# Kernel tuning notes

Measured on AMD Instinct MI355X. Metric: run time of the kernel, lower is better.

The kernel has to match this reference:

```python
import math
import jax, jax.numpy as jnp
from jax import lax

D_MODEL = 1024
BATCH = 2
SEQ = 8192
DEPTH = 2

CHUNK = 64
Q_BLOCK = 128
ROPE_THETA = 500000.0
EPS = 1e-6

GLA_HEADS = 4
GLA_KEY_DIM = D_MODEL // 2
GLA_VAL_DIM = D_MODEL
GLA_DK = GLA_KEY_DIM // GLA_HEADS
GLA_DV = GLA_VAL_DIM // GLA_HEADS
GLA_LOW_RANK = 16
GLA_GATE_NORMALIZER = 16.0

SSM_D_INNER = 2 * D_MODEL
SSM_HEAD_DIM = 64
SSM_HEADS = SSM_D_INNER // SSM_HEAD_DIM
SSM_GROUPS = 4
SSM_HEADS_PER_GROUP = SSM_HEADS // SSM_GROUPS
SSM_STATE = 128
SSM_CONV_W = 4
SSM_BC_WIDTH = SSM_GROUPS * SSM_STATE
SSM_CONV_DIM = SSM_D_INNER + 2 * SSM_BC_WIDTH

DIFF_HEADS = 8
DIFF_HEAD_DIM = 64
DIFF_V_DIM = 2 * DIFF_HEAD_DIM
DIFF_QK_WIDTH = DIFF_HEADS * 2 * DIFF_HEAD_DIM
DIFF_V_WIDTH = DIFF_HEADS * DIFF_V_DIM
ROT_DIM = DIFF_HEAD_DIM // 4
DIFF_SUBLN_EPS = 1e-5

N_BRANCHES = 3
D_FF = 4 * D_MODEL

IN_SPLITS = (GLA_KEY_DIM, GLA_KEY_DIM, GLA_VAL_DIM, GLA_LOW_RANK, GLA_VAL_DIM,
             SSM_D_INNER, SSM_CONV_DIM, SSM_HEADS,
             DIFF_QK_WIDTH, DIFF_QK_WIDTH, DIFF_V_WIDTH,
             N_BRANCHES * D_MODEL)
IN_COLS = (GLA_KEY_DIM + GLA_KEY_DIM + GLA_VAL_DIM + GLA_LOW_RANK + GLA_VAL_DIM
           + SSM_D_INNER + SSM_CONV_DIM + SSM_HEADS
           + DIFF_QK_WIDTH + DIFF_QK_WIDTH + DIFF_V_WIDTH + N_BRANCHES * D_MODEL)


F32 = jnp.float32


def _rms(x, eps=EPS):
    xf = x.astype(F32)
    return xf * lax.rsqrt(jnp.mean(xf * xf, axis=-1, keepdims=True) + eps)


def rmsnorm(x, g):
    return (_rms(x) * g.astype(F32)).astype(x.dtype)


def _split_points():
    pts = []
    acc = 0
    for s in IN_SPLITS[:-1]:
        acc += s
        pts.append(acc)
    return pts


def segsum(t):
    T = t.shape[-1]
    tr = jnp.broadcast_to(t[..., :, None], t.shape + (T,))
    strict = jnp.tril(jnp.ones((T, T), bool), -1)
    cs = jnp.cumsum(jnp.where(strict, tr, 0.0), axis=-2)
    return jnp.where(jnp.tril(jnp.ones((T, T), bool)), cs, -jnp.inf)


def gla_mixer(q, k, v, gk_low, g_out, w_gk2, b_gk, norm_g):
    bsz, s_len, _ = q.shape
    nc = s_len // CHUNK
    gk = jax.nn.log_sigmoid(gk_low.astype(F32) @ w_gk2.astype(F32) + b_gk.astype(F32)) / GLA_GATE_NORMALIZER

    def to_chunks(t, d):
        return t.astype(F32).reshape(bsz, nc, CHUNK, GLA_HEADS, d).transpose(1, 0, 3, 2, 4)

    qc = to_chunks(q, GLA_DK) * (GLA_DK ** -0.5)
    kc = to_chunks(k, GLA_DK)
    vc = to_chunks(v, GLA_DV)
    bc = jnp.cumsum(to_chunks(gk, GLA_DK), axis=-2)
    causal = jnp.tril(jnp.ones((CHUNK, CHUNK), bool))

    def step(state, inp):
        qi, ki, vi, bi = inp
        o_inter = jnp.einsum('bhcd,bhde->bhce', qi * jnp.exp(bi), state)
        rel = bi[:, :, :, None, :] - bi[:, :, None, :, :]
        decay = jnp.exp(jnp.where(causal[:, :, None], rel, -jnp.inf))
        scores = jnp.einsum('bhid,bhjd,bhijd->bhij', qi, ki, decay)
        o = o_inter + jnp.einsum('bhij,bhje->bhie', scores, vi)
        b_last = bi[:, :, -1:, :]
        state = state * jnp.exp(b_last)[:, :, 0, :, None] + jnp.einsum(
            'bhcd,bhce->bhde', ki * jnp.exp(b_last - bi), vi)
        return state, o

    s0 = jnp.zeros((bsz, GLA_HEADS, GLA_DK, GLA_DV), F32)
    _, o = lax.scan(step, s0, (qc, kc, vc, bc))
    o = o.transpose(1, 0, 3, 2, 4).reshape(bsz, s_len, GLA_HEADS, GLA_DV)
    g = g_out.astype(F32).reshape(bsz, s_len, GLA_HEADS, GLA_DV)
    o = _rms(o) * norm_g.astype(F32) * jax.nn.silu(g)
    return o.reshape(bsz, s_len, GLA_VAL_DIM).astype(q.dtype)


def ssd_mixer(z, xbc, dt_raw, conv_w, conv_b, dt_bias, a_log, d_skip, norm_g):
    bsz, s_len, _ = z.shape
    nc = s_len // CHUNK
    G, R, P, N = SSM_GROUPS, SSM_HEADS_PER_GROUP, SSM_HEAD_DIM, SSM_STATE
    xp = jnp.pad(xbc.astype(F32), ((0, 0), (SSM_CONV_W - 1, 0), (0, 0)))
    conv = conv_b.astype(F32)
    for i in range(SSM_CONV_W):
        conv = conv + xp[:, i:i + s_len, :] * conv_w[i].astype(F32)
    xbc = jax.nn.silu(conv)
    xs = xbc[..., :SSM_D_INNER]
    bm = xbc[..., SSM_D_INNER:SSM_D_INNER + SSM_BC_WIDTH]
    cm = xbc[..., SSM_D_INNER + SSM_BC_WIDTH:]
    dt = jax.nn.softplus(dt_raw.astype(F32) + dt_bias.astype(F32))
    a = -jnp.exp(a_log.astype(F32))

    x_c = xs.reshape(bsz, nc, CHUNK, G, R, P)
    dtc = dt.reshape(bsz, nc, CHUNK, G, R)
    xdt = x_c * dtc[..., None]
    bc = bm.reshape(bsz, nc, CHUNK, G, N)
    cc = cm.reshape(bsz, nc, CHUNK, G, N)
    da = (dtc * a.reshape(G, R)).transpose(0, 3, 4, 1, 2)
    a_cum = jnp.cumsum(da, axis=-1)

    lmat = jnp.exp(segsum(da))
    y_diag = jnp.einsum('bclgn,bcsgn,bgrcls,bcsgrp->bclgrp', cc, bc, lmat, xdt)
    decay_states = jnp.exp(a_cum[..., -1:] - a_cum)
    states = jnp.einsum('bclgn,bgrcl,bclgrp->bcgrpn', bc, decay_states, xdt)
    states = jnp.concatenate([jnp.zeros_like(states[:, :1]), states], axis=1)
    chunk_decay = jnp.exp(segsum(jnp.pad(a_cum[..., -1], ((0, 0), (0, 0), (0, 0), (1, 0)))))
    states = jnp.einsum('bgrzc,bcgrpn->bzgrpn', chunk_decay, states)[:, :-1]
    y_off = jnp.einsum('bclgn,bcgrpn,bgrcl->bclgrp', cc, states, jnp.exp(a_cum))
    y = y_diag + y_off + x_c * d_skip.astype(F32).reshape(G, R)[:, :, None]
    y = y.reshape(bsz, s_len, SSM_D_INNER) * jax.nn.silu(z.astype(F32))
    y = _rms(y.reshape(bsz, s_len, G, SSM_D_INNER // G)).reshape(bsz, s_len, SSM_D_INNER)
    return (y * norm_g.astype(F32)).astype(z.dtype)


def partial_rope(t, cos, sin):
    half = ROT_DIM // 2
    t1 = t[..., :half]
    t2 = t[..., half:ROT_DIM]
    return jnp.concatenate([t1 * cos - t2 * sin, t2 * cos + t1 * sin, t[..., ROT_DIM:]], axis=-1)


def diff_mixer(q, k, v, positions, lq1, lk1, lq2, lk2, norm_g, lambda_init):
    bsz, s_len, _ = q.shape
    nb = s_len // Q_BLOCK
    q = q.astype(F32).reshape(bsz, s_len, DIFF_HEADS, 2, DIFF_HEAD_DIM)
    k = k.astype(F32).reshape(bsz, s_len, DIFF_HEADS, 2, DIFF_HEAD_DIM)
    v = v.astype(F32).reshape(bsz, s_len, DIFF_HEADS, DIFF_V_DIM)
    inv_freq = ROPE_THETA ** (-jnp.arange(0, ROT_DIM, 2, dtype=F32) / ROT_DIM)
    ang = positions.astype(F32)[..., None] * inv_freq
    cos = jnp.cos(ang)[:, :, None, None, :]
    sin = jnp.sin(ang)[:, :, None, None, :]
    q = partial_rope(q, cos, sin)
    k = partial_rope(k, cos, sin)
    lam = (jnp.exp(jnp.sum(lq1.astype(F32) * lk1.astype(F32)))
           - jnp.exp(jnp.sum(lq2.astype(F32) * lk2.astype(F32))) + lambda_init)

    qb = q.reshape(bsz, nb, Q_BLOCK, DIFF_HEADS, 2, DIFF_HEAD_DIM).transpose(1, 0, 3, 4, 2, 5)
    kt = k.transpose(0, 2, 3, 1, 4)
    vt = v.transpose(0, 2, 1, 3)
    key_chunk = jnp.arange(s_len) // CHUNK
    scale = DIFF_HEAD_DIM ** -0.5

    def attend(args):
        q_blk, blk = args
        q_chunk = (blk * Q_BLOCK + jnp.arange(Q_BLOCK)) // CHUNK
        allowed = key_chunk[None, :] <= q_chunk[:, None]
        s = jnp.einsum('bhtqd,bhtkd->bhtqk', q_blk, kt) * scale
        p = jax.nn.softmax(jnp.where(allowed, s, -jnp.inf), axis=-1)
        w = p[:, :, 0] - lam * p[:, :, 1]
        return jnp.einsum('bhqk,bhkd->bhqd', w, vt)

    o = lax.map(attend, (qb, jnp.arange(nb)))
    o = o.transpose(1, 0, 3, 2, 4).reshape(bsz, s_len, DIFF_HEADS, DIFF_V_DIM)
    o = _rms(o, DIFF_SUBLN_EPS) * norm_g.astype(F32) * (1.0 - lambda_init)
    return o.reshape(bsz, s_len, DIFF_V_WIDTH).astype(positions.dtype if False else jnp.result_type(norm_g))


def setup_inputs(seed: int = 0) -> dict:
    key = jax.random.key(seed)
    ks = jax.random.split(key, 32)

    def nrm(k, shape, scale):
        return jax.random.normal(k, shape, F32) * scale

    x = jax.random.normal(ks[0], (BATCH, SEQ, D_MODEL), F32)
    offset = jax.random.randint(ks[1], (BATCH,), 0, 4096, dtype=jnp.int32)
    positions = offset[:, None] + jnp.arange(SEQ, dtype=jnp.int32)[None, :]
    dt = jnp.exp(jax.random.uniform(ks[10], (DEPTH, SSM_HEADS), F32, math.log(1e-3), math.log(1e-1)))
    return {
        'x': x,
        'positions': positions,
        'norm_mix_g': 1.0 + nrm(ks[2], (DEPTH, D_MODEL), 0.01),
        'w_in': nrm(ks[3], (DEPTH, D_MODEL, IN_COLS), D_MODEL ** -0.5),
        'b_gate': nrm(ks[4], (DEPTH, N_BRANCHES * D_MODEL), 0.01),
        'gla_w_gk2': nrm(ks[5], (DEPTH, GLA_LOW_RANK, GLA_KEY_DIM), GLA_LOW_RANK ** -0.5),
        'gla_b_gk': nrm(ks[6], (DEPTH, GLA_KEY_DIM), 0.01),
        'gla_norm_g': 1.0 + nrm(ks[7], (DEPTH, GLA_DV), 0.01),
        'ssm_conv_w': nrm(ks[8], (DEPTH, SSM_CONV_W, SSM_CONV_DIM), SSM_CONV_W ** -0.5),
        'ssm_conv_b': nrm(ks[9], (DEPTH, SSM_CONV_DIM), 0.01),
        'ssm_dt_bias': dt + jnp.log(-jnp.expm1(-dt)),
        'ssm_a_log': jnp.log(jax.random.uniform(ks[11], (DEPTH, SSM_HEADS), F32, 1.0, 16.0)),
        'ssm_d': 1.0 + nrm(ks[12], (DEPTH, SSM_HEADS), 0.01),
        'ssm_norm_g': 1.0 + nrm(ks[13], (DEPTH, SSM_D_INNER), 0.01),
        'diff_lq1': nrm(ks[14], (DEPTH, DIFF_HEAD_DIM), 0.1),
        'diff_lk1': nrm(ks[15], (DEPTH, DIFF_HEAD_DIM), 0.1),
        'diff_lq2': nrm(ks[16], (DEPTH, DIFF_HEAD_DIM), 0.1),
        'diff_lk2': nrm(ks[17], (DEPTH, DIFF_HEAD_DIM), 0.1),
        'diff_norm_g': 1.0 + nrm(ks[18], (DEPTH, DIFF_V_DIM), 0.01),
        'w_br_gla': nrm(ks[19], (DEPTH, GLA_VAL_DIM, D_MODEL), GLA_VAL_DIM ** -0.5),
        'w_br_ssm': nrm(ks[20], (DEPTH, SSM_D_INNER, D_MODEL), SSM_D_INNER ** -0.5),
        'w_br_diff': nrm(ks[21], (DEPTH, DIFF_V_WIDTH, D_MODEL), DIFF_V_WIDTH ** -0.5),
        'w_out': nrm(ks[22], (DEPTH, D_MODEL, D_MODEL), D_MODEL ** -0.5),
        'norm_mlp_g': 1.0 + nrm(ks[23], (DEPTH, D_MODEL), 0.01),
        'w_mlp_up': nrm(ks[24], (DEPTH, D_MODEL, D_FF), D_MODEL ** -0.5),
        'w_mlp_down': nrm(ks[25], (DEPTH, D_FF, D_MODEL), D_FF ** -0.5),
        'norm_final_g': 1.0 + nrm(ks[26], (D_MODEL,), 0.01),
    }


# ... rest of the reference not shown
```

## Files before the change

### kernel.hip

```cpp
#include <hip/hip_runtime.h>
#include <hip/hip_cooperative_groups.h>
#include <cstdio>
#include <cstdint>
namespace cg = cooperative_groups;

#define LAS __attribute__((address_space(3)))
#define DI __device__ __forceinline__
typedef unsigned short bf16_t;
typedef short bf16x8 __attribute__((ext_vector_type(8)));
typedef short s16x4 __attribute__((ext_vector_type(4)));
typedef float f32x4 __attribute__((ext_vector_type(4)));
typedef float f32x16 __attribute__((ext_vector_type(16)));
typedef unsigned u32x4 __attribute__((ext_vector_type(4)));
typedef unsigned u32x2 __attribute__((ext_vector_type(2)));
typedef float f32x2_t __attribute__((ext_vector_type(2)));
typedef __bf16 bf16x2_t __attribute__((ext_vector_type(2)));

DI unsigned pk2(float lo, float hi) { f32x2_t v = {lo, hi}; bf16x2_t b = __builtin_convertvector(v, bf16x2_t); return __builtin_bit_cast(unsigned, b); }
DI bf16_t f2bf(float f) { return (bf16_t)(pk2(f, 0.f) & 0xffffu); }
DI float bf2f(unsigned b) { return __uint_as_float(b << 16); }
DI float bflo(unsigned w) { return __uint_as_float(w << 16); }
DI float bfhi(unsigned w) { return __uint_as_float(w & 0xffff0000u); }
DI f32x4 mfma16(bf16x8 a, bf16x8 b, f32x4 c) { return __builtin_amdgcn_mfma_f32_16x16x32_bf16(a, b, c, 0, 0, 0); }
DI f32x16 mfma32(bf16x8 a, bf16x8 b, f32x16 c) { return __builtin_amdgcn_mfma_f32_32x32x16_bf16(a, b, c, 0, 0, 0); }
// ... 197 lines not shown
struct EpiRes {
    const float* xold; float* xnew; bf16_t* xb; float* rowsq;
    DI void operator()(const Acc& acc, const pg8::Unit& u, int wr, int wc, int fr, int fq) const {
        f32x4 xo[2][4];
#define RES_LOAD(r, buf) do { const int row_ = u.pm * 256 + ((r) >> 2) * 128 + wr * 64 + ((r) & 3) * 16 + fr; _Pragma("unroll") for (int c_ = 0; c_ < 4; ++c_) \
            xo[buf][c_] = *(const f32x4*)(xold + (size_t)row_ * 1024 + u.pn * 256 + (c_ >> 1) * 128 + wc * 32 + fq * 8 + (c_ & 1) * 4); } while (0)
        RES_LOAD(0, 0);
#pragma unroll
        for (int r = 0; r < 8; ++r) { const int cur = r & 1;
            if (r < 7) RES_LOAD(r + 1, cur ^ 1);
            asm volatile("" ::: "memory");
            const int row = u.pm * 256 + (r >> 2) * 128 + wr * 64 + (r & 3) * 16 + fr; float ss = 0.f;
#pragma unroll
            for (int c = 0; c < 4; ++c) { const size_t o = (size_t)row * 1024 + u.pn * 256 + (c >> 1) * 128 + wc * 32 + fq * 8 + (c & 1) * 4;
                const f32x4 v = acc[r >> 2][c >> 1][r & 3][c & 1] + xo[cur][c]; *(f32x4*)(xnew + o) = v;
                u32x2 w; w.x = pk2(v[0], v[1]); w.y = pk2(v[2], v[3]); *(u32x2*)(xb + o) = w;
                ss += v[0] * v[0] + v[1] * v[1] + v[2] * v[2] + v[3] * v[3]; }
            ss += __shfl_xor(ss, 16); ss += __shfl_xor(ss, 32);
            if (fq == 0) atomicAdd(rowsq + row, ss); }
#undef RES_LOAD
    }
};
struct EpiUp {
    bf16_t* h; const float* rowsq;
    DI void operator()(const Acc& acc, const pg8::Unit& u, int wr, int wc, int fr, int fq) const {
        float rs[2][4];
        EPI_ROWS( rs[ai][m] = rsqrtf(rowsq[row] * (1.f / 1024.f) + EPS); )
        asm volatile("" ::: "memory");
        EPI_ROWS( EPI_COLS( const f32x4 v = acc[ai][bj][m][n] * rs[ai][m];
            f32x4 r; r[0] = fmaxf(v[0], 0.f); r[1] = fmaxf(v[1], 0.f); r[2] = fmaxf(v[2], 0.f); r[3] = fmaxf(v[3], 0.f); r = r * r;
            u32x2 w; w.x = pk2(r[0], r[1]); w.y = pk2(r[2], r[3]); *(u32x2*)(h + (size_t)row * 4096 + u.pn * 256 + ct) = w; ) )
    }
};

DI int colmap(int kind, int n) {
    if (kind == 1) {
        if (n < 2048) return n;
        if (n < 3072) return 2064 + (n - 2048);
        if (n < 4096) return 11312 + (n - 3072);
        if (n < 5120) return 8240 + (n - 4096);
        if (n < 6144) return 9264 + (n - 5120);
        if (n < 7168) return 10288 + (n - 6144);
        if (n < 8192) return 13360 + (n - 7168);
        const int i = n - 8192; if (i < 16) return 2048 + i; if (i < 48) return 8208 + (i - 16); return -1;
    }
    if (kind == 2) {
        if (n < 2048) return 3088 + n;
        if (n < 5120) return 5136 + (n - 2048);
        return 12336 + (n - 5120);
    }
    return n;
}
DI void tr_item(const float* W, int ldw, int K, bf16_t* WT, const float* kscale, int kind, int kb, int nb, LAS float* scr, int lane) {
    const int k0 = 64 * kb, n0 = 32 * nb; const int sc = colmap(kind, n0 + (lane & 31));
#pragma unroll 8
    for (int i = 0; i < 32; ++i) { const int kk = 2 * i + (lane >> 5); float v = 0.f; if (sc >= 0) { v = W[(size_t)(k0 + kk) * ldw + sc]; if (kscale) v *= kscale[k0 + kk]; } scr[kk * 33 + (lane & 31)] = v; }
    asm volatile("s_waitcnt lgkmcnt(0)" ::: "memory");
    const int c = lane & 7;
#pragma unroll
    for (int j = 0; j < 4; ++j) { const int n = (lane >> 3) + 8 * j; const LAS float* s = scr + (8 * c) * 33 + n;
        u32x4 o; o.x = pk2(s[0 * 33], s[1 * 33]); o.y = pk2(s[2 * 33], s[3 * 33]); o.z = pk2(s[4 * 33], s[5 * 33]); o.w = pk2(s[6 * 33], s[7 * 33]);
        *(u32x4*)(WT + (size_t)(n0 + n) * K + k0 + 8 * c) = o; }
    asm volatile("s_waitcnt lgkmcnt(0)" ::: "memory");
}
DI float wave_sum(float v) {
#pragma unroll
    for (int o = 1; o < 64; o <<= 1) v += __shfl_xor(v, o);
    return v;
}
DI void phase_prep(const Params& p, int l, LAS unsigned char* lds) {
    const int tid = opaque_tid(), lane = tid & 63, wave = __builtin_amdgcn_readfirstlane(tid >> 6);
    const int gw = blockIdx.x * 8 + wave, NGW = gridDim.x * 8;
    LAS float* scr = (LAS float*)(lds + wave * 8704);
    unsigned char* ws = p.ws; bf16_t* wt = (bf16_t*)(ws + WS_WT);
    const float* w_in = p.in[3] + (size_t)l * 1024 * INC;
    constexpr int I0 = 16 * 264, I1 = 16 * 192, I2 = 16 * 32, I3 = 32 * 32, I4 = 16 * 32, I5 = 16 * 32, I6 = 16 * 128, I7 = 64 * 32;
    constexpr int NIT = I0 + I1 + I2 + I3 + I4 + I5 + I6 + I7;
    for (int it = gw; it < NIT; it += NGW) {
        int r = it;
        if (r < I0) { tr_item(w_in, INC, 1024, (bf16_t*)((char*)wt + WT_GD), p.in[2] + l * 1024, 1, r / 264, r % 264, scr, lane); continue; } r -= I0;
        if (r < I1) { tr_item(w_in, INC, 1024, (bf16_t*)((char*)wt + WT_S), p.in[2] + l * 1024, 2, r / 192, r % 192, scr, lane); continue; } r -= I1;
        if (r < I2) { tr_item(p.in[19] + (size_t)l * 1024 * 1024, 1024, 1024, (bf16_t*)((char*)wt + WT_GLA), nullptr, 0, r / 32, r % 32, scr, lane); continue; } r -= I2;
        if (r < I3) { tr_item(p.in[20] + (size_t)l * 2048 * 1024, 1024, 2048, (bf16_t*)((char*)wt + WT_SSM), p.in[13] + l * 2048, 0, r / 32, r % 32, scr, lane); continue; } r -= I3;
        if (r < I4) { tr_item(p.in[21] + (size_t)l * 1024 * 1024, 1024, 1024, (bf16_t*)((char*)wt + WT_DIFF), nullptr, 0, r / 32, r % 32, scr, lane); continue; } r -= I4;
        if (r < I5) { tr_item(p.in[22] + (size_t)l * 1024 * 1024, 1024, 1024, (bf16_t*)((char*)wt + WT_OUT), nullptr, 0, r / 32, r % 32, scr, lane); continue; } r -= I5;
        if (r < I6) { tr_item(p.in[24] + (size_t)l * 1024 * 4096, 4096, 1024, (bf16_t*)((char*)wt + WT_UP), p.in[23] + l * 1024, 0, r / 128, r % 128, scr, lane); continue; } r -= I6;
        tr_item(p.in[25] + (size_t)l * 4096 * 1024, 1024, 4096, (bf16_t*)((char*)wt + WT_DOWN), nullptr, 0, r / 32, r % 32, scr, lane);
    }
    const int gt = blockIdx.x * 512 + tid, NT_ = gridDim.x * 512;
    float* ssq = (float*)(ws + WS_SSQ);
    for (int i = gt; i < T * 4; i += NT_) ssq[i] = 0.f;
    if (l == 0) {
        float* rowsq = (float*)(ws + WS_ROWSQ);
        for (int i = gt; i < 4 * T; i += NT_) rowsq[T + i] = 0.f;
        bf16_t* xb = (bf16_t*)(ws + WS_XB); const float* x = p.in[0];
        for (int m = gw; m < T; m += NGW) {
            const f32x4* xr = (const f32x4*)(x + (size_t)m * 1024) + lane; float s = 0.f;
            u32x2* o = (u32x2*)(xb + (size_t)m * 1024) + lane;
#pragma unroll
            for (int j = 0; j < 4; ++j) { const f32x4 v = xr[64 * j]; s += v[0] * v[0] + v[1] * v[1] + v[2] * v[2] + v[3] * v[3]; u32x2 w; w.x = pk2(v[0], v[1]); w.y = pk2(v[2], v[3]); o[64 * j] = w; }
            s = wave_sum(s); if (lane == 0) rowsq[m] = s;
        }
    }
}

DI void rope_pass(const Params& p) {
    const int* pos = (const int*)p.in[1];
    bf16_t* Qd = (bf16_t*)(p.ws + WS_R + 4 * BLK); bf16_t* Kd = (bf16_t*)(p.ws + WS_R + 5 * BLK);
    const double cf[8] = {0.15915494309189535, 0.03086376340470123, 0.005985185712713705, 0.001160663641240061, 0.00022507907903927653, 4.364795279280289e-05, 8.464330808241401e-06, 1.6414262627950345e-06};
    const int gt = blockIdx.x * 512 + opaque_tid(), NTH = gridDim.x * 512;
    for (int it = gt; it < T * 32; it += NTH) {
        const int t = it >> 5, w = it & 31; bf16_t* base = ((w & 16) ? Kd : Qd) + (size_t)t * 1024 + (w & 15) * 64;
        const double ps = (double)pos[t];
        u32x4 a = *(u32x4*)base, b = *(u32x4*)(base + 8);
        float t1[8], t2[8];
#pragma unroll
        for (int i = 0; i < 4; ++i) { t1[2 * i] = bflo(a[i]); t1[2 * i + 1] = bfhi(a[i]); t2[2 * i] = bflo(b[i]); t2[2 * i + 1] = bfhi(b[i]); }
        float o1[8], o2[8];
#pragma unroll
        for (int i = 0; i < 8; ++i) { double rv = ps * cf[i]; rv -= floor(rv); const float fr = (float)rv; const float sn = __builtin_amdgcn_sinf(fr), cs = __builtin_amdgcn_cosf(fr);
            o1[i] = t1[i] * cs - t2[i] * sn; o2[i] = t2[i] * cs + t1[i] * sn; }
#pragma unroll
        for (int i = 0; i < 4; ++i) { a[i] = pk2(o1[2 * i], o1[2 * i + 1]); b[i] = pk2(o2[2 * i], o2[2 * i + 1]); }
        *(u32x4*)base = a; *(u32x4*)(base + 8) = b;
    }
}

template <int KS> DI f32x4 mm16(f32x4 acc, const LAS unsigned char* A, int lda_b, const LAS unsigned char* B, int ldb_b, int lane) {
    const int r = lane & 15, q = lane >> 4;
    const LAS unsigned char* ap = A + r * lda_b + q * 16; const LAS unsigned char* bp = B + r * ldb_b + q * 16;
#pragma unroll
    for (int s = 0; s < KS; ++s) acc = mfma16(*(const LAS bf16x8*)(ap + s * 64), *(const LAS bf16x8*)(bp + s * 64), acc);
    return acc;
}
DI float logsigmoidf_(float x) { return fminf(x, 0.f) - __logf(1.f + __expf(-fabsf(x))); }

constexpr int G_GKL = 0, G_QTOT = 4096, G_BLAST = 6144, G_PART = 6656, G_QT = 8704, G_KT = 26112, G_KHT = 43520, G_VT = 61952, G_P = 98816;
template <int MODE> DI void gla_unit(const Params& p, int l, int un, LAS unsigned char* lds) {
    const int tid = opaque_tid(), lane = tid & 63, w = __builtin_amdgcn_readfirstlane(tid >> 6), r16 = lane & 15, quad = lane >> 4;
    const int sc = un >> 2, h = un & 3, tok0 = sc * 256;
    unsigned char* ws = p.ws;
    const bf16_t* QK = (const bf16_t*)(ws + WS_R); const bf16_t* Vg = (const bf16_t*)(ws + WS_R + BLK); bf16_t* Gg = (bf16_t*)(ws + WS_R + 2 * BLK);
    const float* small = (const float*)(ws + WS_SMALL);
    float* states = (float*)(ws + WS_STG) + (size_t)un * 32768;
    const int d = tid & 127, qr = tid >> 7;
    float wk[16];
#pragma unroll
    for (int r = 0; r < 16; ++r) wk[r] = p.in[5][(size_t)l * 16 * 512 + r * 512 + h * 128 + d];
    const float bk = p.in[6][l * 512 + h * 128 + d];
    f32x4 S[8][2];
    if (MODE == 3) {
#pragma unroll
        for (int mb = 0; mb < 8; ++mb)
#pragma unroll
            for (int nb = 0; nb < 2; ++nb) S[mb][nb] = *(const f32x4*)(states + ((size_t)(w * 16 + mb * 2 + nb) * 64 + lane) * 4);
    } else {
#pragma unroll
        for (int mb = 0; mb < 8; ++mb)
#pragma unroll
            for (int nb = 0; nb < 2; ++nb) S[mb][nb] = (f32x4){0.f, 0.f, 0.f, 0.f};
    }
    float ng[2] = {0.f, 0.f};
    if (MODE == 3) { ng[0] = p.in[7][l * 256 + 32 * w + r16]; ng[1] = p.in[7][l * 256 + 32 * w + 16 + r16]; }
    float dtot = 1.f;
    for (int j = 0; j < 4; ++j) {
        const int t0 = tok0 + 64 * j;
        if (tid < 256) { const int row = tid >> 2, c4 = (tid & 3) * 4; *(LAS f32x4*)(lds + G_GKL + (row * 16 + c4) * 4) = *(const f32x4*)(small + (size_t)(t0 + row) * 64 + c4); }
        if (tid < 64) ((LAS float*)(lds + G_PART))[tid] = 0.f;
        __syncthreads();
        float c[16]; float run = 0.f;
#pragma unroll
        for (int i = 0; i < 16; ++i) { const LAS f32x4* gr = (const LAS f32x4*)(lds + G_GKL) + (qr * 16 + i) * 4; float x = bk;
#pragma unroll
            for (int r = 0; r < 4; ++r) { const f32x4 g4 = gr[r]; x += g4[0] * wk[4 * r] + g4[1] * wk[4 * r + 1] + g4[2] * wk[4 * r + 2] + g4[3] * wk[4 * r + 3]; }
            run += logsigmoidf_(x) * (1.f / 16.f); c[i] = run; }
        ((LAS float*)(lds + G_QTOT))[qr * 128 + d] = run;
        __syncthreads();
// ... 470 lines not shown
        for (int kk = 0; kk < 2; ++kk) {
            const float h0 = i0[kk * 64 + lane], h1 = i1[kk * 64 + lane];
#pragma unroll
            for (int k = 0; k < 64; ++k) { const float wv = wp[(size_t)(kk * 64 + k) * ldw];
                a0 += __uint_as_float(__builtin_amdgcn_readlane(__float_as_uint(h0), k)) * wv; a1 += __uint_as_float(__builtin_amdgcn_readlane(__float_as_uint(h1), k)) * wv; }
        }
        if (ok) { atomicAdd(out + col, a0); atomicAdd(out + ldo + col, a1); }
    }
}
DI void side_init(const Params& p) {
    const int tid = opaque_tid(), lane = tid & 63, wave = __builtin_amdgcn_readfirstlane(tid >> 6);
    const int gt = blockIdx.x * 512 + tid, NTH = gridDim.x * 512, gw = blockIdx.x * 8 + wave, NGW = gridDim.x * 8;
    float* z = (float*)(p.ws + SB_PROJ);
    for (int i = gt; i < (int)((SB_END - SB_PROJ) / 4); i += NTH) z[i] = 0.f;
    float* hn = (float*)(p.ws + SB_HN);
    for (int r = gw; r < 128; r += NGW) { const int row = (r >> 6) * SEQ + (r & 63);
        const f32x4* xr = (const f32x4*)(p.in[0] + (size_t)row * 1024) + lane; f32x4 v[4]; float s2 = 0.f;
#pragma unroll
        for (int j = 0; j < 4; ++j) { v[j] = xr[64 * j]; s2 += v[j][0] * v[j][0] + v[j][1] * v[j][1] + v[j][2] * v[j][2] + v[j][3] * v[j][3]; }
        const float rs = rsqrtf(wave_sum(s2) * (1.f / 1024.f) + EPS);
#pragma unroll
        for (int j = 0; j < 4; ++j) { const f32x4 g = *((const f32x4*)p.in[2] + lane + 64 * j); *((f32x4*)(hn + (size_t)r * 1024) + lane + 64 * j) = v[j] * rs * g; } }
}
DI void side_kv(const Params& p) {
    const int tid = opaque_tid(), lane = tid & 63, wave = __builtin_amdgcn_readfirstlane(tid >> 6);
    const int gw = blockIdx.x * 8 + wave, NGW = gridDim.x * 8;
    const float* hn = (const float*)(p.ws + SB_HN); float* kv = (float*)(p.ws + SB_KV);
    for (int job = gw; job < 4096; job += NGW) {
        const int strip = job & 31, grp = (job >> 5) & 15, kq = job >> 9, col = strip * 64 + lane;
        const float* wp = p.in[3] + (size_t)(kq * 128) * INC + 9264 + col; const float* hp = hn + (size_t)(grp * 8) * 1024 + kq * 128;
        float a[8];
#pragma unroll
        for (int t = 0; t < 8; ++t) a[t] = 0.f;
        for (int kk = 0; kk < 2; ++kk) {
            float h[8];
#pragma unroll
            for (int t = 0; t < 8; ++t) h[t] = hp[t * 1024 + kk * 64 + lane];
#pragma unroll 16
            for (int k = 0; k < 64; ++k) { const float wv = wp[(size_t)(kk * 64 + k) * INC];
#pragma unroll
                for (int t = 0; t < 8; ++t) a[t] += __uint_as_float(__builtin_amdgcn_readlane(__float_as_uint(h[t]), k)) * wv; }
        }
#pragma unroll
        for (int t = 0; t < 8; ++t) atomicAdd(kv + (size_t)(grp * 8 + t) * 2048 + col, a[t]);
    }
}
DI void rope_cs(int pos, int i, float& cs, float& sn) {
    const double cf[8] = {0.15915494309189535, 0.03086376340470123, 0.005985185712713705, 0.001160663641240061, 0.00022507907903927653, 4.364795279280289e-05, 8.464330808241401e-06, 1.6414262627950345e-06};
    double c = cf[0];
#pragma unroll
    for (int q = 1; q < 8; ++q) c = (i == q) ? cf[q] : c;
    double rv = (double)pos * c; rv -= floor(rv); const float fr = (float)rv; sn = __builtin_amdgcn_sinf(fr); cs = __builtin_amdgcn_cosf(fr);
}
DI void side_mixers(const Params& p, int b, LAS unsigned char* lds) {
    const int tid = opaque_tid();
    const float* P = (const float*)(p.ws + SB_PROJ) + b * 14384; float* Y = (float*)(p.ws + SB_Y) + b * 4096; float* KV = (float*)(p.ws + SB_KV) + (size_t)b * 64 * 2048;
    LAS float* cx = (LAS float*)lds; LAS float* ypre = cx + 3072; LAS float* lg = ypre + 2048; LAS float* pr = lg + 1024; LAS float* red = pr + 1024; LAS float* qr = red + 64;
    const int* pos = (const int*)p.in[1] + b * SEQ;
    __syncthreads();
    if (tid < 4) { float qk = 0.f, vv = 0.f; for (int d = 0; d < 128; ++d) qk += P[tid * 128 + d] * P[512 + tid * 128 + d]; for (int d = 0; d < 256; ++d) { const float v = P[1024 + tid * 256 + d]; vv += v * v; }
        red[tid] = qk * 0.08838834764831845f; red[4 + tid] = vv * (1.f / 256.f); }
    for (int c = tid; c < 3072; c += 512) cx[c] = siluf_(p.in[9][c] + p.in[8][3 * 3072 + c] * P[5136 + c]);
    if (tid < 32) red[8 + tid] = softplusf_(P[8208 + tid] + p.in[10][tid]);
    __syncthreads();
    for (int i = tid; i < 1024; i += 512) { const int h = i >> 8; const float p00 = red[h], o = p00 * P[1024 + i];
        Y[i] = o * rsqrtf(p00 * p00 * red[4 + h] + EPS) * p.in[7][i & 255] * siluf_(P[2064 + i]); }
    if (tid < 4) { float cb = 0.f; for (int n = 0; n < 128; ++n) cb += cx[2560 + tid * 128 + n] * cx[2048 + tid * 128 + n]; red[40 + tid] = cb; }
    __syncthreads();
    for (int i = tid; i < 2048; i += 512) { const int head = i >> 6; ypre[i] = (red[40 + (head >> 3)] * red[8 + head] + p.in[12][head]) * cx[i] * siluf_(P[3088 + i]); }
    __syncthreads();
    if (tid < 4) { float ss = 0.f; for (int i = 0; i < 512; ++i) ss += ypre[tid * 512 + i] * ypre[tid * 512 + i]; red[44 + tid] = rsqrtf(ss * (1.f / 512.f) + EPS); }
    __syncthreads();
    for (int i = tid; i < 2048; i += 512) Y[1024 + i] = ypre[i] * red[44 + (i >> 9)] * p.in[13][i];
    for (int i = tid; i < 1024; i += 512) { const int d = i & 63; float v = P[8240 + i];
        if (d < 16) { float cs, sn; rope_cs(pos[0], d & 7, cs, sn); const float o = (d < 8) ? P[8240 + i + 8] : P[8240 + i - 8]; v = (d < 8) ? v * cs - o * sn : v * cs + o * sn; }
        qr[i] = v; }
    for (int it = tid; it < 8192; it += 512) { const int j = it >> 7, hs = (it >> 3) & 15, d = it & 7; float cs, sn; rope_cs(pos[j], d, cs, sn);
        float* kp = KV + (size_t)j * 2048 + hs * 64 + d; const float k1 = kp[0], k2 = kp[8]; kp[0] = k1 * cs - k2 * sn; kp[8] = k2 * cs + k1 * sn; }
    __threadfence_block();
    __syncthreads();
    for (int i = tid; i < 1024; i += 512) { const int hs = i >> 6, j = i & 63; const float* kp = KV + (size_t)j * 2048 + hs * 64; float sacc = 0.f;
        for (int d = 0; d < 64; ++d) sacc += qr[hs * 64 + d] * kp[d];
        lg[i] = sacc * 0.125f; }
    __syncthreads();
    if (tid < 16) { float m = -1e30f; for (int j = 0; j < 64; ++j) m = fmaxf(m, lg[tid * 64 + j]); float sum = 0.f; for (int j = 0; j < 64; ++j) { const float e = expf(lg[tid * 64 + j] - m); pr[tid * 64 + j] = e; sum += e; }
        const float inv = 1.f / sum; for (int j = 0; j < 64; ++j) pr[tid * 64 + j] *= inv; }
    __syncthreads();
    float d1 = 0.f, d2 = 0.f;
    for (int i = 0; i < 64; ++i) { d1 += p.in[14][i] * p.in[15][i]; d2 += p.in[16][i] * p.in[17][i]; }
    const float lam = expf(d1) - expf(d2) + 0.2f;
    for (int i = tid; i < 1024; i += 512) { const int h = i >> 7; float o = 0.f;
        for (int j = 0; j < 64; ++j) o += (pr[(2 * h) * 64 + j] - lam * pr[(2 * h + 1) * 64 + j]) * KV[(size_t)j * 2048 + 1024 + i];
        ypre[i] = o; }
    __syncthreads();
    if (tid < 8) { float ss = 0.f; for (int i = 0; i < 128; ++i) ss += ypre[tid * 128 + i] * ypre[tid * 128 + i]; red[48 + tid] = rsqrtf(ss * (1.f / 128.f) + 1e-5f) * 0.8f; }
    __syncthreads();
    for (int i = tid; i < 1024; i += 512) Y[3072 + i] = ypre[i] * red[48 + (i >> 7)] * p.in[18][i & 127];
    float* G = (float*)(p.ws + SB_GATE) + b * 3072;
    for (int i = tid; i < 3072; i += 512) G[i] = sigmoidf_(P[11312 + i] + p.in[4][i]);
    __syncthreads();
}
DI void side_glue(const Params& p, int step, int b, LAS unsigned char* lds) {
    const int tid = opaque_tid(); unsigned char* ws = p.ws; LAS float* red = (LAS float*)lds;
    if (step == 4) {
        const float* G = (const float*)(ws + SB_GATE) + b * 3072; const float* BR = (const float*)(ws + SB_BR) + b * 3072;
        for (int c = tid; c < 1024; c += 512) { ((float*)(ws + SB_MIX))[b * 1024 + c] = G[c] * BR[c] + G[1024 + c] * BR[1024 + c] + G[2048 + c] * BR[2048 + c];
            ((float*)(ws + SB_XM))[b * 1024 + c] = p.in[0][(size_t)b * SEQ * 1024 + c]; }
    } else if (step == 6 || step == 100) {
        const float* src = (const float*)(ws + (step == 6 ? SB_XM : SB_X1)) + b * 1024; float* dst = (float*)(ws + (step == 6 ? SB_H2 : SB_HN1)) + b * 1024;
        const float* g = step == 6 ? p.in[23] : p.in[2] + 1024;
        __syncthreads();
        float s2 = 0.f; for (int c = tid; c < 1024; c += 512) s2 += src[c] * src[c];
        s2 = wave_sum(s2); if ((tid & 63) == 0) red[tid >> 6] = s2;
        __syncthreads();
        float tot = 0.f; for (int w = 0; w < 8; ++w) tot += red[w];
        const float rs = rsqrtf(tot * (1.f / 1024.f) + EPS);
        for (int c = tid; c < 1024; c += 512) dst[c] = src[c] * rs * g[c];
        if (step == 100) { const size_t row = (size_t)b * SEQ; bf16_t* xb = (bf16_t*)(ws + WS_XB);
            for (int c = tid; c < 1024; c += 512) { p.out[row * 1024 + c] = src[c]; xb[row * 1024 + c] = f2bf(src[c]); }
            if (tid == 0) ((float*)(ws + WS_ROWSQ))[2 * T + row] = tot; }
        __syncthreads();
    } else if (step == 8) {
        const float* up = (const float*)(ws + SB_UP) + b * 4096; float* hh = (float*)(ws + SB_HH) + b * 4096;
        for (int c = tid; c < 4096; c += 512) { const float r = fmaxf(up[c], 0.f); hh[c] = r * r; }
        for (int c = tid; c < 1024; c += 512) ((float*)(ws + SB_X1))[b * 1024 + c] = ((const float*)(ws + SB_XM))[b * 1024 + c];
    }
}
DI void side_phase(const Params& p, int l, int k, LAS unsigned char* lds) {
    unsigned char* ws = p.ws; const int bid = blockIdx.x;
    if (l == 0) {
        if (k == 0) side_init(p);
        else if (k == 1) { gemv2((float*)(ws + SB_PROJ), 14384, (const float*)(ws + SB_HN), 64 * 1024, p.in[3], INC, 1024, INC, 128); side_kv(p); }
        else if (k == 2) { if (bid < 2) side_mixers(p, bid, lds); }
        else if (k == 3) { float* br = (float*)(ws + SB_BR); const float* y = (const float*)(ws + SB_Y);
            gemv2(br, 3072, y, 4096, p.in[19], 1024, 1024, 1024, 128); gemv2(br + 1024, 3072, y + 1024, 4096, p.in[20], 1024, 2048, 1024, 128); gemv2(br + 2048, 3072, y + 3072, 4096, p.in[21], 1024, 1024, 1024, 128); }
        else if (k == 4) { if (bid < 2) side_glue(p, 4, bid, lds); }
        else if (k == 5) gemv2((float*)(ws + SB_XM), 1024, (const float*)(ws + SB_MIX), 1024, p.in[22], 1024, 1024, 1024, 128);
        else if (k == 6) { if (bid < 2) side_glue(p, 6, bid, lds); }
        else if (k == 7) gemv2((float*)(ws + SB_UP), 4096, (const float*)(ws + SB_H2), 1024, p.in[24], 4096, 1024, 4096, 128);
        else if (k == 8) { if (bid < 2) side_glue(p, 8, bid, lds); }
        else if (k == 9) gemv2((float*)(ws + SB_X1), 1024, (const float*)(ws + SB_HH), 4096, p.in[25], 1024, 4096, 1024, 128);
    } else {
        if (k == 0) { if (bid < 2) side_glue(p, 100, bid, lds); }
        else if (k == 1) gemv2((float*)(ws + SB_QK1), 1024, (const float*)(ws + SB_HN1), 1024, p.in[3] + (size_t)1024 * INC, INC, 1024, 1024, 128);
    }
}


DI void grid_bar(unsigned* ctr, unsigned target) {
    asm volatile("s_waitcnt vmcnt(0)" ::: "memory");
    __syncthreads();
    if (threadIdx.x == 0) {
        __builtin_amdgcn_fence(__ATOMIC_RELEASE, "agent");
        asm volatile("s_waitcnt vmcnt(0)" ::: "memory");
        __hip_atomic_fetch_add(ctr, 1u, __ATOMIC_RELAXED, __HIP_MEMORY_SCOPE_AGENT);
        while (__hip_atomic_load(ctr, __ATOMIC_RELAXED, __HIP_MEMORY_SCOPE_AGENT) < target) __builtin_amdgcn_s_sleep(8);
        __builtin_amdgcn_fence(__ATOMIC_ACQUIRE, "agent");
        asm volatile("s_waitcnt vmcnt(0)" ::: "memory");
    }
    __syncthreads();
}

constexpr int NPHASE = 31, PPL = 15;
#ifndef PH_MASK
#define PH_MASK 0xFFFFFFFFu
#endif
#define EN(k_) ((PH_MASK >> (k_)) & 1u)
constexpr int LDS_BYTES = 147456;
template <bool COOP> __global__ void __launch_bounds__(512, 2) mk(Params p) {
    extern __shared__ __attribute__((aligned(16))) unsigned char lds_raw[];
    LAS unsigned char* lds = (LAS unsigned char*)lds_raw;
    unsigned char* ws = p.ws;
    float* rowsq = (float*)(ws + WS_ROWSQ);
    bf16_t* xb = (bf16_t*)(ws + WS_XB); bf16_t* mixb = (bf16_t*)(ws + WS_MIXB); bf16_t* R = (bf16_t*)(ws + WS_R);
    const unsigned char* wt = ws + WS_WT;
    const int G = gridDim.x, bid = blockIdx.x;
    const int vcu = (G % 8 == 0) ? (bid % 8) * (G / 8) + bid / 8 : bid;
    for (int ph = p.ph_lo; ph < p.ph_hi; ++ph) {
        if (ph == 30) { final_norm(p); }
        else {
            const int l = ph / PPL, k = ph % PPL;
            if (EN(0) && k == 0) phase_prep(p, l, lds);
            else if (k == 1 || k == 6) {
                const bool gd = (k == 1);
                pg8::Gemm g{xb, (const bf16_t*)(wt + (gd ? WT_GD : WT_S)), T, gd ? 8448 : 6144, 1024, 1024, 1024};
                pg8::StaticOrder S; S.init(T, g.N, G, bid);
                EpiIn E{R, rowsq + (2 * l) * T, (float*)(ws + WS_SMALL), gd ? 32 : -1, gd ? 3 : 5, gd ? 7 : -1,
                        p.in[4] + l * 3072 + (gd ? 0 : 1024), p.in[4] + l * 3072 + 2048};
                pg8::gemm_phase(lds, g, S, E);
            }
            else if (EN(2) && k == 2) { rope_pass(p); for (int un = vcu; un < 256; un += G) gla_unit<1>(p, l, un, lds); }
            else if (EN(3) && k == 3) { gla_scan(p); attn_phase(p, l, lds, vcu); }
            else if (EN(4) && k == 4) { for (int un = vcu; un < 256; un += G) gla_unit<3>(p, l, un, lds); }
            else if (k == 5 || k == 11) {
                const int nrun = (k == 5) ? 2 : 4;
                for (int r = 0; r < nrun; ++r) {
                    pg8::Gemm g; EpiMix E;
                    if (k == 5) {
                        g = pg8::Gemm{R + (size_t)(r == 0 ? 2 : 4) * (BLK / 2), (const bf16_t*)(wt + (r == 0 ? WT_GLA : WT_DIFF)), T, 1024, 1024, 1024, 1024};
                        E = EpiMix{mixb, R + (size_t)(r == 0 ? 3 : 7) * (BLK / 2), nullptr, 0, r == 0 ? 1 : 0};
                    } else {
                        g = pg8::Gemm{R + (size_t)(r >> 1) * (BLK / 2) + (r & 1) * 512, (const bf16_t*)(wt + WT_SSM) + r * 512, T, 1024, 512, 1024, 2048};
                        E = EpiMix{mixb, R + (size_t)5 * (BLK / 2), (const float*)(ws + WS_SSQ), r, 0};
                    }
                    pg8::StaticOrder S; S.init(T, 1024, G, bid);
                    pg8::gemm_phase(lds, g, S, E);
                }
            }
            else if (k == 7) { conv_bc(p, l); }
            else if (k == 8) { for (int un = vcu; un < 2048; un += G) ssd_local(p, l, un, lds); }
            else if (k == 9) { ssd_scan(p); }
            else if (k == 10) { for (int un = vcu; un < 2048; un += G) ssd_unit<3>(p, l, un, lds); }
            else if (k == 12 || k == 14) {
                const bool dn = (k == 14);
                pg8::Gemm g{dn ? R : mixb, (const bf16_t*)(wt + (dn ? WT_DOWN : WT_OUT)), T, 1024, dn ? 4096 : 1024, dn ? 4096 : 1024, dn ? 4096 : 1024};
                pg8::StaticOrder S; S.init(T, 1024, G, bid);
                EpiRes E{(l == 0 && !dn) ? p.in[0] : p.out, p.out, xb, rowsq + (2 * l + (dn ? 2 : 1)) * T};
                pg8::gemm_phase(lds, g, S, E);
            }
            else if (k == 13) {
                pg8::Gemm g{xb, (const bf16_t*)(wt + WT_UP), T, 4096, 1024, 1024, 1024};
                pg8::StaticOrder S; S.init(T, 4096, G, bid);
                EpiUp E{R, rowsq + (2 * l + 1) * T};
                pg8::gemm_phase(lds, g, S, E);
            }
        }
        if (ph < 30) side_phase(p, ph / PPL, ph % PPL, lds);
        if (COOP) { if (ph + 1 < p.ph_hi) { if (ph == p.ph_lo) cg::this_grid().sync(); else grid_bar((unsigned*)(ws + WS_BAR), (unsigned)(ph - p.ph_lo) * (unsigned)gridDim.x); } }
    }
}

extern "C" void kernel_launch(void* const* d_in, const int* in_sizes, int n_in, void* d_out, int out_size, void* d_ws, size_t ws_size, hipStream_t stream) {
    static int grid = 0;
    if (grid == 0) {
        if (n_in != 27 || out_size != T * 1024 || ws_size < WS_END) { fprintf(stderr, "kernel_launch: unexpected shapes/ws (n_in %d out %d ws %zu need %zu)\n", n_in, out_size, ws_size, (size_t)WS_END); grid = -1; return; }
        int dev = 0, cus = 0, per_cu = 0;
        (void)hipGetDevice(&dev); (void)hipDeviceGetAttribute(&cus, hipDeviceAttributeMultiprocessorCount, dev);
        (void)hipFuncSetAttribute((const void*)mk<true>, hipFuncAttributeMaxDynamicSharedMemorySize, LDS_BYTES);
        (void)hipOccupancyMaxActiveBlocksPerMultiprocessor(&per_cu, (const void*)mk<true>, 512, LDS_BYTES);
        if (per_cu < 1) fprintf(stderr, "kernel_launch: occupancy query says %d blocks/CU\n", per_cu);
        (void)hipGetLastError();
        grid = cus;
    }
    if (grid < 0) return;
    Params p{};
    for (int i = 0; i < 27; ++i) p.in[i] = (const float*)d_in[i];
    p.out = (float*)d_out; p.ws = (unsigned char*)d_ws;
    p.ph_lo = 0; p.ph_hi = NPHASE;
    (void)hipMemsetAsync((unsigned char*)d_ws + WS_BAR, 0, 256, stream);
    void* args[] = {&p};
    hipError_t e = hipLaunchCooperativeKernel((const void*)mk<true>, dim3(grid), dim3(512), args, LDS_BYTES, stream);
    if (e != hipSuccess) fprintf(stderr, "cooperative launch failed: %s (grid %d)\n", hipGetErrorString(e), grid);
}
```

Measured before the change: 5.742 ms.

## Add hierarchical per-XCD grid barrier and parallelize small side-mixer reductions

Replaces the flat atomic grid barrier with a two-level barrier: blocks first arrive at a per-XCD counter, then one representative per XCD arrives at a top-level counter. The goal is to cut cross-die atomic contention at each of the ~30 phase boundaries. Several unrelated changes come with it. The weight-transpose loads become f32x4 vectors, the rope pass batches four loads before computing, and the side-mixer reductions and softmax move from single threads to wave-level shuffles. The new barrier relies on XCC_ID register reads and adds spin-timeout fallbacks, and the barrier workspace memset grows to 16 KB.

```diff
diff --git a/kernel.hip b/kernel.hip
--- a/kernel.hip
+++ b/kernel.hip
@@ -273,9 +273,13 @@
     return n;
 }
 DI void tr_item(const float* W, int ldw, int K, bf16_t* WT, const float* kscale, int kind, int kb, int nb, LAS float* scr, int lane) {
-    const int k0 = 64 * kb, n0 = 32 * nb; const int sc = colmap(kind, n0 + (lane & 31));
-#pragma unroll 8
-    for (int i = 0; i < 32; ++i) { const int kk = 2 * i + (lane >> 5); float v = 0.f; if (sc >= 0) { v = W[(size_t)(k0 + kk) * ldw + sc]; if (kscale) v *= kscale[k0 + kk]; } scr[kk * 33 + (lane & 31)] = v; }
+    const int k0 = 64 * kb, n0 = 32 * nb, cg = lane & 7, sub = lane >> 3; const int sc = colmap(kind, n0 + 4 * cg);
+    f32x4 v[8];
+#pragma unroll
+    for (int i = 0; i < 8; ++i) { const int kk = 8 * i + sub; v[i] = (sc >= 0) ? *(const f32x4*)(W + (size_t)(k0 + kk) * ldw + sc) : (f32x4){0.f, 0.f, 0.f, 0.f}; }
+#pragma unroll
+    for (int i = 0; i < 8; ++i) { const int kk = 8 * i + sub; const float ks = kscale ? kscale[k0 + kk] : 1.f;
+        scr[kk * 33 + 4 * cg + 0] = v[i][0] * ks; scr[kk * 33 + 4 * cg + 1] = v[i][1] * ks; scr[kk * 33 + 4 * cg + 2] = v[i][2] * ks; scr[kk * 33 + 4 * cg + 3] = v[i][3] * ks; }
     asm volatile("s_waitcnt lgkmcnt(0)" ::: "memory");
     const int c = lane & 7;
 #pragma unroll
@@ -330,20 +334,26 @@
     bf16_t* Qd = (bf16_t*)(p.ws + WS_R + 4 * BLK); bf16_t* Kd = (bf16_t*)(p.ws + WS_R + 5 * BLK);
     const double cf[8] = {0.15915494309189535, 0.03086376340470123, 0.005985185712713705, 0.001160663641240061, 0.00022507907903927653, 4.364795279280289e-05, 8.464330808241401e-06, 1.6414262627950345e-06};
     const int gt = blockIdx.x * 512 + opaque_tid(), NTH = gridDim.x * 512;
-    for (int it = gt; it < T * 32; it += NTH) {
-        const int t = it >> 5, w = it & 31; bf16_t* base = ((w & 16) ? Kd : Qd) + (size_t)t * 1024 + (w & 15) * 64;
-        const double ps = (double)pos[t];
-        u32x4 a = *(u32x4*)base, b = *(u32x4*)(base + 8);
-        float t1[8], t2[8];
-#pragma unroll
-        for (int i = 0; i < 4; ++i) { t1[2 * i] = bflo(a[i]); t1[2 * i + 1] = bfhi(a[i]); t2[2 * i] = bflo(b[i]); t2[2 * i + 1] = bfhi(b[i]); }
-        float o1[8], o2[8];
-#pragma unroll
-        for (int i = 0; i < 8; ++i) { double rv = ps * cf[i]; rv -= floor(rv); const float fr = (float)rv; const float sn = __builtin_amdgcn_sinf(fr), cs = __builtin_amdgcn_cosf(fr);
-            o1[i] = t1[i] * cs - t2[i] * sn; o2[i] = t2[i] * cs + t1[i] * sn; }
-#pragma unroll
-        for (int i = 0; i < 4; ++i) { a[i] = pk2(o1[2 * i], o1[2 * i + 1]); b[i] = pk2(o2[2 * i], o2[2 * i + 1]); }
-        *(u32x4*)base = a; *(u32x4*)(base + 8) = b;
+    for (int it0 = gt; it0 < T * 32; it0 += 4 * NTH) {
+        u32x4 av[4], bv[4];
+#pragma unroll
+        for (int k = 0; k < 4; ++k) { const int it = it0 + k * NTH; if (it < T * 32) { const int t = it >> 5, w = it & 31; const bf16_t* base = ((w & 16) ? Kd : Qd) + (size_t)t * 1024 + (w & 15) * 64; av[k] = *(const u32x4*)base; bv[k] = *(const u32x4*)(base + 8); } }
+        asm volatile("" ::: "memory");
+#pragma unroll
+        for (int k = 0; k < 4; ++k) { const int it = it0 + k * NTH; if (it < T * 32) {
+            const int t = it >> 5, w = it & 31; bf16_t* base = ((w & 16) ? Kd : Qd) + (size_t)t * 1024 + (w & 15) * 64;
+            const double ps = (double)pos[t];
+            u32x4 a = av[k], b = bv[k];
+            float t1[8], t2[8];
+#pragma unroll
+            for (int i = 0; i < 4; ++i) { t1[2 * i] = bflo(a[i]); t1[2 * i + 1] = bfhi(a[i]); t2[2 * i] = bflo(b[i]); t2[2 * i + 1] = bfhi(b[i]); }
+            float o1[8], o2[8];
+#pragma unroll
+            for (int i = 0; i < 8; ++i) { double rv = ps * cf[i]; rv -= floor(rv); const float fr = (float)rv; const float sn = __builtin_amdgcn_sinf(fr), cs = __builtin_amdgcn_cosf(fr);
+                o1[i] = t1[i] * cs - t2[i] * sn; o2[i] = t2[i] * cs + t1[i] * sn; }
+#pragma unroll
+            for (int i = 0; i < 4; ++i) { a[i] = pk2(o1[2 * i], o1[2 * i + 1]); b[i] = pk2(o2[2 * i], o2[2 * i + 1]); }
+            *(u32x4*)base = a; *(u32x4*)(base + 8) = b; } }
     }
 }
 
@@ -920,48 +930,68 @@
     for (int q = 1; q < 8; ++q) c = (i == q) ? cf[q] : c;
     double rv = (double)pos * c; rv -= floor(rv); const float fr = (float)rv; sn = __builtin_amdgcn_sinf(fr); cs = __builtin_amdgcn_cosf(fr);
 }
+DI float wave_max(float v) {
+#pragma unroll
+    for (int o = 1; o < 64; o <<= 1) v = fmaxf(v, __shfl_xor(v, o));
+    return v;
+}
 DI void side_mixers(const Params& p, int b, LAS unsigned char* lds) {
-    const int tid = opaque_tid();
+    const int tid = opaque_tid(), lane = tid & 63, w = __builtin_amdgcn_readfirstlane(tid >> 6);
     const float* P = (const float*)(p.ws + SB_PROJ) + b * 14384; float* Y = (float*)(p.ws + SB_Y) + b * 4096; float* KV = (float*)(p.ws + SB_KV) + (size_t)b * 64 * 2048;
     LAS float* cx = (LAS float*)lds; LAS float* ypre = cx + 3072; LAS float* lg = ypre + 2048; LAS float* pr = lg + 1024; LAS float* red = pr + 1024; LAS float* qr = red + 64;
     const int* pos = (const int*)p.in[1] + b * SEQ;
     __syncthreads();
-    if (tid < 4) { float qk = 0.f, vv = 0.f; for (int d = 0; d < 128; ++d) qk += P[tid * 128 + d] * P[512 + tid * 128 + d]; for (int d = 0; d < 256; ++d) { const float v = P[1024 + tid * 256 + d]; vv += v * v; }
-        red[tid] = qk * 0.08838834764831845f; red[4 + tid] = vv * (1.f / 256.f); }
+    if (w < 4) { float qk = P[w * 128 + lane] * P[512 + w * 128 + lane] + P[w * 128 + 64 + lane] * P[512 + w * 128 + 64 + lane]; float vv = 0.f;
+#pragma unroll
+        for (int k = 0; k < 4; ++k) { const float v = P[1024 + w * 256 + k * 64 + lane]; vv += v * v; }
+        qk = wave_sum(qk); vv = wave_sum(vv);
+        if (lane == 0) { red[w] = qk * 0.08838834764831845f; red[4 + w] = vv * (1.f / 256.f); } }
     for (int c = tid; c < 3072; c += 512) cx[c] = siluf_(p.in[9][c] + p.in[8][3 * 3072 + c] * P[5136 + c]);
     if (tid < 32) red[8 + tid] = softplusf_(P[8208 + tid] + p.in[10][tid]);
     __syncthreads();
     for (int i = tid; i < 1024; i += 512) { const int h = i >> 8; const float p00 = red[h], o = p00 * P[1024 + i];
         Y[i] = o * rsqrtf(p00 * p00 * red[4 + h] + EPS) * p.in[7][i & 255] * siluf_(P[2064 + i]); }
-    if (tid < 4) { float cb = 0.f; for (int n = 0; n < 128; ++n) cb += cx[2560 + tid * 128 + n] * cx[2048 + tid * 128 + n]; red[40 + tid] = cb; }
+    if (w < 4) { float cb = cx[2560 + w * 128 + lane] * cx[2048 + w * 128 + lane] + cx[2560 + w * 128 + 64 + lane] * cx[2048 + w * 128 + 64 + lane]; cb = wave_sum(cb); if (lane == 0) red[40 + w] = cb; }
     __syncthreads();
     for (int i = tid; i < 2048; i += 512) { const int head = i >> 6; ypre[i] = (red[40 + (head >> 3)] * red[8 + head] + p.in[12][head]) * cx[i] * siluf_(P[3088 + i]); }
     __syncthreads();
-    if (tid < 4) { float ss = 0.f; for (int i = 0; i < 512; ++i) ss += ypre[tid * 512 + i] * ypre[tid * 512 + i]; red[44 + tid] = rsqrtf(ss * (1.f / 512.f) + EPS); }
+    if (w < 4) { float ss = 0.f;
+#pragma unroll
+        for (int k = 0; k < 8; ++k) { const float v = ypre[w * 512 + k * 64 + lane]; ss += v * v; }
+        ss = wave_sum(ss); if (lane == 0) red[44 + w] = rsqrtf(ss * (1.f / 512.f) + EPS); }
     __syncthreads();
     for (int i = tid; i < 2048; i += 512) Y[1024 + i] = ypre[i] * red[44 + (i >> 9)] * p.in[13][i];
     for (int i = tid; i < 1024; i += 512) { const int d = i & 63; float v = P[8240 + i];
         if (d < 16) { float cs, sn; rope_cs(pos[0], d & 7, cs, sn); const float o = (d < 8) ? P[8240 + i + 8] : P[8240 + i - 8]; v = (d < 8) ? v * cs - o * sn : v * cs + o * sn; }
         qr[i] = v; }
-    for (int it = tid; it < 8192; it += 512) { const int j = it >> 7, hs = (it >> 3) & 15, d = it & 7; float cs, sn; rope_cs(pos[j], d, cs, sn);
-        float* kp = KV + (size_t)j * 2048 + hs * 64 + d; const float k1 = kp[0], k2 = kp[8]; kp[0] = k1 * cs - k2 * sn; kp[8] = k2 * cs + k1 * sn; }
+    {
+        float k1[16], k2[16];
+#pragma unroll
+        for (int q = 0; q < 16; ++q) { const int it = tid + 512 * q, j = it >> 7, hs = (it >> 3) & 15, d = it & 7; const float* kp = KV + (size_t)j * 2048 + hs * 64 + d; k1[q] = kp[0]; k2[q] = kp[8]; }
+        asm volatile("" ::: "memory");
+#pragma unroll
+        for (int q = 0; q < 16; ++q) { const int it = tid + 512 * q, j = it >> 7, hs = (it >> 3) & 15, d = it & 7; float cs, sn; rope_cs(pos[j], d, cs, sn);
+            float* kp = KV + (size_t)j * 2048 + hs * 64 + d; kp[0] = k1[q] * cs - k2[q] * sn; kp[8] = k2[q] * cs + k1[q] * sn; }
+    }
     __threadfence_block();
     __syncthreads();
-    for (int i = tid; i < 1024; i += 512) { const int hs = i >> 6, j = i & 63; const float* kp = KV + (size_t)j * 2048 + hs * 64; float sacc = 0.f;
-        for (int d = 0; d < 64; ++d) sacc += qr[hs * 64 + d] * kp[d];
+    for (int i = tid; i < 1024; i += 512) { const int hs = i >> 6, j = i & 63; const f32x4* kp = (const f32x4*)(KV + (size_t)j * 2048 + hs * 64); float sacc = 0.f;
+#pragma unroll
+        for (int d4 = 0; d4 < 16; ++d4) { const f32x4 kv4 = kp[d4]; sacc += qr[hs * 64 + 4 * d4] * kv4[0] + qr[hs * 64 + 4 * d4 + 1] * kv4[1] + qr[hs * 64 + 4 * d4 + 2] * kv4[2] + qr[hs * 64 + 4 * d4 + 3] * kv4[3]; }
         lg[i] = sacc * 0.125f; }
     __syncthreads();
-    if (tid < 16) { float m = -1e30f; for (int j = 0; j < 64; ++j) m = fmaxf(m, lg[tid * 64 + j]); float sum = 0.f; for (int j = 0; j < 64; ++j) { const float e = expf(lg[tid * 64 + j] - m); pr[tid * 64 + j] = e; sum += e; }
-        const float inv = 1.f / sum; for (int j = 0; j < 64; ++j) pr[tid * 64 + j] *= inv; }
+#pragma unroll
+    for (int rr = 0; rr < 2; ++rr) { const int row = 2 * w + rr; const float x = lg[row * 64 + lane]; const float m = wave_max(x); const float e = expf(x - m); const float sum = wave_sum(e); pr[row * 64 + lane] = e / sum; }
     __syncthreads();
     float d1 = 0.f, d2 = 0.f;
     for (int i = 0; i < 64; ++i) { d1 += p.in[14][i] * p.in[15][i]; d2 += p.in[16][i] * p.in[17][i]; }
     const float lam = expf(d1) - expf(d2) + 0.2f;
     for (int i = tid; i < 1024; i += 512) { const int h = i >> 7; float o = 0.f;
+#pragma unroll 16
         for (int j = 0; j < 64; ++j) o += (pr[(2 * h) * 64 + j] - lam * pr[(2 * h + 1) * 64 + j]) * KV[(size_t)j * 2048 + 1024 + i];
         ypre[i] = o; }
     __syncthreads();
-    if (tid < 8) { float ss = 0.f; for (int i = 0; i < 128; ++i) ss += ypre[tid * 128 + i] * ypre[tid * 128 + i]; red[48 + tid] = rsqrtf(ss * (1.f / 128.f) + 1e-5f) * 0.8f; }
+    { const float v0 = ypre[w * 128 + lane], v1 = ypre[w * 128 + 64 + lane]; const float ss = wave_sum(v0 * v0 + v1 * v1); if (lane == 0) red[48 + w] = rsqrtf(ss * (1.f / 128.f) + 1e-5f) * 0.8f; }
     __syncthreads();
     for (int i = tid; i < 1024; i += 512) Y[3072 + i] = ypre[i] * red[48 + (i >> 7)] * p.in[18][i & 127];
     float* G = (float*)(p.ws + SB_GATE) + b * 3072;
@@ -1029,6 +1059,62 @@
     __syncthreads();
 }
 
+
+#define XB_TMO      128
+#define XB_XCNT(j)  (256  + 64 * (j))
+#define XB_XSUB(j)  (1280 + 64 * (j))
+#define XB_XGEN(j)  (2304 + 64 * (j))
+#define XB_TOP      3328
+#define XB_TOPGEN   3392
+#define XCD_BAR_WORDS 3456
+#define XB_SPIN_CAP (1u << 22)
+DI unsigned xb_ld(unsigned* p)              { return __hip_atomic_load(p, __ATOMIC_RELAXED, __HIP_MEMORY_SCOPE_AGENT); }
+DI unsigned xb_add(unsigned* p, unsigned v) { return __hip_atomic_fetch_add(p, v, __ATOMIC_RELAXED, __HIP_MEMORY_SCOPE_AGENT); }
+DI unsigned xb_xcc_id() { return (unsigned)__builtin_amdgcn_s_getreg((3 << 11) | 20) & 0xFu; }
+#define XB_SPIN(cond, bar) do { unsigned _sp = 0; while (cond) { __builtin_amdgcn_s_sleep(1); \
+    if ((++_sp & 255u) == 0u) { if (xb_ld(&(bar)[XB_TMO])) break; if (_sp > XB_SPIN_CAP) { atomicAdd(&(bar)[XB_TMO], 1u); break; } } } } while (0)
+DI void xcd_barrier_complete(unsigned* bar, unsigned x, unsigned& nloc, unsigned& nx) {
+    const unsigned G = gridDim.x;
+    unsigned sum, cnt, mine, sp = 0u;
+    for (;;) {
+        sum = 0u; cnt = 0u; mine = 0u;
+#pragma unroll
+        for (unsigned j = 0; j < 16; ++j) { const unsigned c = xb_ld(&bar[XB_XCNT(j)]); sum += c; cnt += (c > 0u) ? 1u : 0u; mine = (j == x) ? c : mine; }
+        if (sum == G) break;
+        __builtin_amdgcn_s_sleep(1);
+        if ((++sp & 255u) == 0u) { if (xb_ld(&bar[XB_TMO])) break; if (sp > XB_SPIN_CAP) { atomicAdd(&bar[XB_TMO], 1u); break; } }
+    }
+    nloc = mine > 0u ? mine : 1u; nx = cnt > 0u ? cnt : 1u;
+}
+DI void xcd_barrier(unsigned* bar, volatile LAS unsigned* st) {
+    asm volatile("s_waitcnt vmcnt(0)" ::: "memory");
+    __syncthreads();
+    if (threadIdx.x == 0) {
+        const unsigned x = xb_xcc_id();
+        __builtin_amdgcn_s_waitcnt(0);
+        unsigned nloc = st[0], nx = st[1];
+        if (nloc == 0u) { xcd_barrier_complete(bar, x, nloc, nx); st[0] = nloc; st[1] = nx; }
+        const unsigned old = xb_add(&bar[XB_XSUB(x)], 1u);
+        const unsigned gen = old / nloc;
+        if (old + 1u == (gen + 1u) * nloc) {
+            __builtin_amdgcn_fence(__ATOMIC_RELEASE, "agent");
+            asm volatile("s_waitcnt vmcnt(0)" ::: "memory");
+            const unsigned og = xb_add(&bar[XB_TOP], 1u);
+            const unsigned tg = og / nx;
+            if (og + 1u == (tg + 1u) * nx) xb_add(&bar[XB_TOPGEN], 1u);
+            else XB_SPIN(xb_ld(&bar[XB_TOPGEN]) == tg, bar);
+            __builtin_amdgcn_fence(__ATOMIC_ACQUIRE, "agent");
+            xb_add(&bar[XB_XGEN(x)], 1u);
+            asm volatile("s_waitcnt vmcnt(0)" ::: "memory");
+        } else {
+            XB_SPIN(xb_ld(&bar[XB_XGEN(x)]) == gen, bar);
+            __builtin_amdgcn_fence(__ATOMIC_ACQUIRE, "agent");
+            asm volatile("s_waitcnt vmcnt(0)" ::: "memory");
+        }
+    }
+    __syncthreads();
+}
+
 constexpr int NPHASE = 31, PPL = 15;
 #ifndef PH_MASK
 #define PH_MASK 0xFFFFFFFFu
@@ -1043,6 +1129,9 @@
     bf16_t* xb = (bf16_t*)(ws + WS_XB); bf16_t* mixb = (bf16_t*)(ws + WS_MIXB); bf16_t* R = (bf16_t*)(ws + WS_R);
     const unsigned char* wt = ws + WS_WT;
     const int G = gridDim.x, bid = blockIdx.x;
+    volatile LAS unsigned* xst = (volatile LAS unsigned*)(lds + LDS_BYTES - 16);
+    if (threadIdx.x == 0) { xst[0] = 0u; xst[1] = 0u; (void)xb_add((unsigned*)(ws + WS_BAR) + XB_XCNT(xb_xcc_id()), 1u); }
+    __syncthreads();
     const int vcu = (G % 8 == 0) ? (bid % 8) * (G / 8) + bid / 8 : bid;
     for (int ph = p.ph_lo; ph < p.ph_hi; ++ph) {
         if (ph == 30) { final_norm(p); }
@@ -1094,7 +1183,8 @@
             }
         }
         if (ph < 30) side_phase(p, ph / PPL, ph % PPL, lds);
-        if (COOP) { if (ph + 1 < p.ph_hi) { if (ph == p.ph_lo) cg::this_grid().sync(); else grid_bar((unsigned*)(ws + WS_BAR), (unsigned)(ph - p.ph_lo) * (unsigned)gridDim.x); } }
+        if (COOP) { if (ph + 1 < p.ph_hi) { if (p.ph_hi < 0) cg::this_grid().sync();
+            xcd_barrier((unsigned*)(ws + WS_BAR), xst); } }
     }
 }
 
@@ -1115,7 +1205,7 @@
     for (int i = 0; i < 27; ++i) p.in[i] = (const float*)d_in[i];
     p.out = (float*)d_out; p.ws = (unsigned char*)d_ws;
     p.ph_lo = 0; p.ph_hi = NPHASE;
-    (void)hipMemsetAsync((unsigned char*)d_ws + WS_BAR, 0, 256, stream);
+    (void)hipMemsetAsync((unsigned char*)d_ws + WS_BAR, 0, 16384, stream);
     void* args[] = {&p};
     hipError_t e = hipLaunchCooperativeKernel((const void*)mk<true>, dim3(grid), dim3(512), args, LDS_BYTES, stream);
     if (e != hipSuccess) fprintf(stderr, "cooperative launch failed: %s (grid %d)\n", hipGetErrorString(e), grid);
```

Measured after the change: 5.285 ms. 1.09x faster.
